# Kernel optimization log

Measured on AMD Instinct MI355X. Metric: run time of the kernel, lower is better.

Reference implementation:

```python
import math
import jax, jax.numpy as jnp
from jax import lax

D_MODEL = 1024
BATCH = 32
SEQ = 256
DEPTH = 4
DEC_BATCH = 8
DEC_SEQ = 4096
PAST_LEN = 256

GRID_W = 64
N_EVEN = (DEPTH + 1) // 2
N_ODD = DEPTH // 2
A_WIDTH = D_MODEL // 2
A_GROUPS = 4
A_CH = A_WIDTH // A_GROUPS
CHUNK = 128
B_WIDTH = D_MODEL // 2
HYENA_ORDER = 2
FILTER_BANDS = 16
FILTER_EMB = 2 * FILTER_BANDS + 1
FILTER_HIDDEN = 64
IN_EVEN = 2 * A_WIDTH + (HYENA_ORDER + 1) * B_WIDTH
MIX_EVEN = A_WIDTH + B_WIDTH
MLA_HEADS = 8
Q_RANK = D_MODEL // 2
KV_RANK = D_MODEL // 4
NOPE_DIM = 128
ROPE_DIM = 64
V_DIM = 128
QK_DIM = NOPE_DIM + ROPE_DIM
ROPE_BASE = 10000.0
Q_BLOCK = 128
D_FF = ((8 * D_MODEL // 3 + 127) // 128) * 128
EPS = 1e-6


def rmsnorm(x, g):
    xf = x.astype(jnp.float32)
    y = xf * lax.rsqrt(jnp.mean(xf * xf, axis=-1, keepdims=True) + EPS)
    return (y * g.astype(jnp.float32)).astype(x.dtype)


def dwconv3(x, w, b):
    xp = jnp.pad(x, ((0, 0), (1, 1), (0, 0)))
    return xp[:, :-2] * w[0] + xp[:, 1:-1] * w[1] + xp[:, 2:] * w[2] + b


def adaln(cond, w, b):
    m = jax.nn.silu(cond) @ w + b
    return jnp.split(m[:, None, :], 6, axis=-1)


def axial_rope(x, seq_len):
    rows = seq_len // GRID_W
    row = jnp.repeat(jnp.arange(rows), GRID_W)
    col = jnp.tile(jnp.arange(GRID_W), rows)
    half = ROPE_DIM // 2
    inv = 1.0 / (ROPE_BASE ** (jnp.arange(0, half, 2, dtype=jnp.float32) / half))

    def rot(xa, pos):
        ang = pos.astype(jnp.float32)[:, None] * inv[None]
        cos = jnp.cos(ang)[None, :, None, :]
        sin = jnp.sin(ang)[None, :, None, :]
        x1, x2 = jnp.split(xa.astype(jnp.float32), 2, axis=-1)
        return jnp.concatenate([x1 * cos - x2 * sin, x2 * cos + x1 * sin], axis=-1)

    xr, xc = jnp.split(x, 2, axis=-1)
    return jnp.concatenate([rot(xr, row), rot(xc, col)], axis=-1).astype(x.dtype)


def rope_heads(x, seq_len):
    return jnp.concatenate([x[..., :NOPE_DIM], axial_rope(x[..., NOPE_DIM:], seq_len)], axis=-1)


def hyena_filters(L, w1, b1, w2, b2, w3, freq, decay):
    f32 = jnp.float32
    t = jnp.arange(L, dtype=f32)
    tn = t / L
    bands = jnp.arange(1, FILTER_BANDS + 1, dtype=f32)
    ang = (2.0 * math.pi) * tn[:, None] * bands[None]
    z = jnp.concatenate([tn[:, None], jnp.sin(ang), jnp.cos(ang)], axis=-1)
    fr = freq.astype(f32)
    h = jnp.sin(fr * (z @ w1.astype(f32) + b1.astype(f32)))
    h = jnp.sin(fr * (h @ w2.astype(f32) + b2.astype(f32)))
    h = (h @ w3.astype(f32)).reshape(L, HYENA_ORDER, B_WIDTH)
    dist = jnp.abs(t - L // 2) / L
    h = h * jnp.exp(-jnp.abs(decay.astype(f32))[None] * dist[:, None, None])
    return h / (jnp.sum(jnp.abs(h), axis=0, keepdims=True) + EPS)


def long_conv(u, h, d):
    L = u.shape[1]
    n = 2 * L
    y = jnp.fft.irfft(jnp.fft.rfft(u, n=n, axis=1) * jnp.fft.rfft(h, n=n, axis=0)[None], n=n, axis=1)
    return y[:, L // 2: L // 2 + L] + u * d.astype(jnp.float32)


def even_mixer(h, P, i):
    B, L, _ = h.shape
    p = h @ P['mix_w_in'][i]
    u, v = jnp.split(jax.nn.gelu(p[..., :2 * A_WIDTH]), 2, axis=-1)
    v = v.reshape(B, L // CHUNK, CHUNK, A_GROUPS, A_CH)
    s = jnp.einsum('gpq,bnqgc->bnpgc', P['sgu_w'][i], v) + P['sgu_b'][i].T[None, None, :, :, None]
    a_out = u * s.reshape(B, L, A_WIDTH)
    xb = dwconv3(p[..., 2 * A_WIDTH:], P['hy_conv_w'][i], P['hy_conv_b'][i]).astype(jnp.float32)
    vb, x1, x2 = jnp.split(xb, 3, axis=-1)
    filt = hyena_filters(L, P['hy_f_w1'][i], P['hy_f_b1'][i], P['hy_f_w2'][i], P['hy_f_b2'][i],
                         P['hy_f_w3'][i], P['hy_f_freq'][i], P['hy_decay'][i])
    d = P['hy_d'][i]
    z = x1 * long_conv(vb, filt[:, 0], d[0])
    z = x2 * long_conv(z, filt[:, 1], d[1])
    return jnp.concatenate([a_out, z.astype(h.dtype)], axis=-1) @ P['mix_w_out'][i]


def mla_queries(h, P, j):
    B, L, _ = h.shape
    q = (rmsnorm(h @ P['mla_w_dq'][j], P['mla_q_norm'][j]) @ P['mla_w_uq'][j]).reshape(B, L, MLA_HEADS, QK_DIM)
    return rmsnorm(q, P['mla_q_head_norm'][j])


def mla_compress(h, P, j):
    dkv = h @ P['mla_w_dkv'][j]
    return rmsnorm(dkv[..., :KV_RANK], P['mla_kv_norm'][j]), dkv[..., KV_RANK:]


def mla_expand(ckv, krope, P, j):
    B, L, _ = ckv.shape
    kv = (ckv @ P['mla_w_ukv'][j]).reshape(B, L, MLA_HEADS, NOPE_DIM + V_DIM)
    k = jnp.concatenate([kv[..., :NOPE_DIM],
                         jnp.broadcast_to(krope[:, :, None, :], (B, L, MLA_HEADS, ROPE_DIM))], axis=-1)
    return rmsnorm(k, P['mla_k_head_norm'][j]), kv[..., NOPE_DIM:]


def block_attention(q, k, v):
    B, Lq, H, Dk = q.shape
    nb = Lq // Q_BLOCK
    scale = 1.0 / math.sqrt(Dk)
    qb = q.reshape(B, nb, Q_BLOCK, H, Dk).transpose(1, 0, 2, 3, 4)

    def one(qblk):
        s = jnp.einsum('bqhd,bkhd->bhqk', qblk, k).astype(jnp.float32) * scale
        pr = jax.nn.softmax(s, axis=-1)
        return jnp.einsum('bhqk,bkhd->bqhd', pr.astype(v.dtype), v)

    out = lax.map(one, qb)
    return out.transpose(1, 0, 2, 3, 4).reshape(B, Lq, H * v.shape[-1])


def conv_ffn(h, P, l):
    up = dwconv3(h @ P['ffn_w_up'][l], P['ffn_conv_w'][l], P['ffn_conv_b'][l])
    g, u = jnp.split(up, 2, axis=-1)
    return (jax.nn.silu(g) * u) @ P['ffn_w_down'][l]


def trunk(x, cond, P, ctx_cache):
    B, L, _ = x.shape
    latent = ctx_cache is not None
    new_ckv = []
    new_kr = []
    for l in range(DEPTH):
        sh1, sc1, g1, sh2, sc2, g2 = adaln(cond, P['ada_w'][l], P['ada_b'][l])
        h = rmsnorm(x, P['norm_g'][l, 0]) * (1.0 + sc1) + sh1
        if l % 2 == 0:
            out = even_mixer(h, P, l // 2)
        else:
            j = l // 2
            q = mla_queries(h, P, j)
            ckv, kr = mla_compress(h, P, j)
            k, v = mla_expand(ckv, kr, P, j)
            if latent:
                q = rope_heads(q, L)
                k = rope_heads(k, L)
                kc, vc = mla_expand(ctx_cache[0][:, j], ctx_cache[1][:, j], P, j)
                k = jnp.concatenate([k, kc], axis=1)
                v = jnp.concatenate([v, vc], axis=1)
            else:
                new_ckv.append(ckv)
                new_kr.append(kr)
            out = block_attention(q, k, v) @ P['mla_w_o'][j]
        x = x + g1 * out
        h = rmsnorm(x, P['norm_g'][l, 1]) * (1.0 + sc2) + sh2
        x = x + g2 * conv_ffn(h, P, l)
    return x, new_ckv, new_kr


def setup_inputs(seed: int = 0) -> dict:
    key = jax.random.key(seed)
    ks = iter(jax.random.split(key, 64))

    def nrm(shape, scale):
        return jax.random.normal(next(ks), shape, jnp.float32) * scale

    def gain(shape):
        return 1.0 + nrm(shape, 0.05)

    D = D_MODEL
    return {
        'x_prompt': nrm((BATCH, SEQ, D), 1.0),
        'x_sample': nrm((DEC_BATCH, DEC_SEQ, D), 1.0),
        'cache_ckv': nrm((DEC_BATCH, N_ODD, PAST_LEN, KV_RANK), 1.0),
        'cache_krope': nrm((DEC_BATCH, N_ODD, PAST_LEN, ROPE_DIM), 1.0),
        'c': nrm((DEC_BATCH, D), 1.0),
        'c_ctx': nrm((D,), 1.0),
        'ada_w': nrm((DEPTH, D, 6 * D), 0.5 * D ** -0.5),
        'ada_b': nrm((DEPTH, 6 * D), 0.02),
        'norm_g': gain((DEPTH, 2, D)),
        'mix_w_in': nrm((N_EVEN, D, IN_EVEN), D ** -0.5),
        'sgu_w': nrm((N_EVEN, A_GROUPS, CHUNK, CHUNK), CHUNK ** -0.5),
        'sgu_b': nrm((N_EVEN, A_GROUPS, CHUNK), 0.02),
        'hy_conv_w': nrm((N_EVEN, 3, (HYENA_ORDER + 1) * B_WIDTH), 3 ** -0.5),
        'hy_conv_b': nrm((N_EVEN, (HYENA_ORDER + 1) * B_WIDTH), 0.02),
        'hy_f_w1': nrm((N_EVEN, FILTER_EMB, FILTER_HIDDEN), FILTER_EMB ** -0.5),
        'hy_f_b1': nrm((N_EVEN, FILTER_HIDDEN), 0.02),
        'hy_f_w2': nrm((N_EVEN, FILTER_HIDDEN, FILTER_HIDDEN), FILTER_HIDDEN ** -0.5),
        'hy_f_b2': nrm((N_EVEN, FILTER_HIDDEN), 0.02),
        'hy_f_w3': nrm((N_EVEN, FILTER_HIDDEN, HYENA_ORDER * B_WIDTH), FILTER_HIDDEN ** -0.5),
        'hy_f_freq': 1.0 + nrm((N_EVEN, FILTER_HIDDEN), 0.1),
        'hy_decay': jax.random.uniform(next(ks), (N_EVEN, HYENA_ORDER, B_WIDTH), jnp.float32, 3.0, 15.0),
        'hy_d': nrm((N_EVEN, HYENA_ORDER, B_WIDTH), 0.1),
        'mix_w_out': nrm((N_EVEN, MIX_EVEN, D), MIX_EVEN ** -0.5),
        'mla_w_dq': nrm((N_ODD, D, Q_RANK), D ** -0.5),
        'mla_q_norm': gain((N_ODD, Q_RANK)),
        'mla_w_uq': nrm((N_ODD, Q_RANK, MLA_HEADS * QK_DIM), Q_RANK ** -0.5),
        'mla_w_dkv': nrm((N_ODD, D, KV_RANK + ROPE_DIM), D ** -0.5),
        'mla_kv_norm': gain((N_ODD, KV_RANK)),
        'mla_w_ukv': nrm((N_ODD, KV_RANK, MLA_HEADS * (NOPE_DIM + V_DIM)), KV_RANK ** -0.5),
        'mla_q_head_norm': gain((N_ODD, QK_DIM)),
        'mla_k_head_norm': gain((N_ODD, QK_DIM)),
        'mla_w_o': nrm((N_ODD, MLA_HEADS * V_DIM, D), (MLA_HEADS * V_DIM) ** -0.5),
        'ffn_w_up': nrm((DEPTH, D, 2 * D_FF), D ** -0.5),
        'ffn_conv_w': nrm((DEPTH, 3, 2 * D_FF), 3 ** -0.5),
        'ffn_conv_b': nrm((DEPTH, 2 * D_FF), 0.02),
        'ffn_w_down': nrm((DEPTH, D_FF, D), D_FF ** -0.5),
    }


def reference(x_prompt, x_sample, cache_ckv, cache_krope, c, c_ctx,
              ada_w, ada_b, norm_g,
              mix_w_in, sgu_w, sgu_b, hy_conv_w, hy_conv_b,
              hy_f_w1, hy_f_b1, hy_f_w2, hy_f_b2, hy_f_w3, hy_f_freq, hy_decay, hy_d, mix_w_out,
              mla_w_dq, mla_q_norm, mla_w_uq, mla_w_dkv, mla_kv_norm, mla_w_ukv,
              mla_q_head_norm, mla_k_head_norm, mla_w_o,
              ffn_w_up, ffn_conv_w, ffn_conv_b, ffn_w_down):
    P = {
        'ada_w': ada_w, 'ada_b': ada_b, 'norm_g': norm_g,
        'mix_w_in': mix_w_in, 'sgu_w': sgu_w, 'sgu_b': sgu_b,
        'hy_conv_w': hy_conv_w, 'hy_conv_b': hy_conv_b,
        'hy_f_w1': hy_f_w1, 'hy_f_b1': hy_f_b1, 'hy_f_w2': hy_f_w2, 'hy_f_b2': hy_f_b2,
        'hy_f_w3': hy_f_w3, 'hy_f_freq': hy_f_freq, 'hy_decay': hy_decay, 'hy_d': hy_d,
        'mix_w_out': mix_w_out,
        'mla_w_dq': mla_w_dq, 'mla_q_norm': mla_q_norm, 'mla_w_uq': mla_w_uq,
        'mla_w_dkv': mla_w_dkv, 'mla_kv_norm': mla_kv_norm, 'mla_w_ukv': mla_w_ukv,
        'mla_q_head_norm': mla_q_head_norm, 'mla_k_head_norm': mla_k_head_norm, 'mla_w_o': mla_w_o,
        'ffn_w_up': ffn_w_up, 'ffn_conv_w': ffn_conv_w, 'ffn_conv_b': ffn_conv_b, 'ffn_w_down': ffn_w_down,
    }
    y_prompt, ckv_list, kr_list = trunk(x_prompt, c_ctx[None, :], P, None)
    new_cache_ckv = jnp.stack(ckv_list, axis=1)
    new_cache_krope = jnp.stack(kr_list, axis=1)
# ... rest of the reference not shown
```

## Files before the change

### kernel.hip

```cpp
#include <hip/hip_runtime.h>
#include <hip/hip_cooperative_groups.h>
#include <cstdio>
namespace cg = cooperative_groups;

typedef unsigned short u16;
using bf16x8 = __attribute__((ext_vector_type(8))) short;
using f32x4 = __attribute__((ext_vector_type(4))) float;
using f32x16 = __attribute__((ext_vector_type(16))) float;
#define DI __device__ __forceinline__

constexpr int T = 40960;
constexpr int TP = 8192;
constexpr int TK = 43008;
constexpr float EPS = 1e-6f;
constexpr size_t LDS_BYTES = 139264;

constexpr size_t OFF_WMIXIN = 0;
constexpr size_t OFF_WMIXOUT = OFF_WMIXIN + (size_t)2 * 2560 * 1024 * 2;
constexpr size_t OFF_WDQKV = OFF_WMIXOUT + (size_t)2 * 1024 * 1024 * 2;
constexpr size_t OFF_WUQ = OFF_WDQKV + (size_t)2 * 1024 * 1024 * 2;
constexpr size_t OFF_WUKV = OFF_WUQ + (size_t)2 * 1536 * 512 * 2;
constexpr size_t OFF_WO = OFF_WUKV + (size_t)2 * 2048 * 256 * 2;
constexpr size_t OFF_WSGU = OFF_WO + (size_t)2 * 1024 * 1024 * 2;
constexpr size_t OFF_WUP = OFF_WSGU + (size_t)2 * 4 * 128 * 128 * 2;
// ... 74 lines not shown
DI unsigned xb_add(unsigned* p, unsigned v) { return __hip_atomic_fetch_add(p, v, __ATOMIC_RELAXED, __HIP_MEMORY_SCOPE_AGENT); }
DI unsigned xb_xcc_id() { return (unsigned)__builtin_amdgcn_s_getreg((3 << 11) | 20) & 0xFu; }
#define XB_SPIN(cond, bar) do { unsigned _sp = 0; while (cond) { __builtin_amdgcn_s_sleep(1); \
    if ((++_sp & 255u) == 0u) { if (xb_ld(&(bar)[XB_TMO])) break; if (_sp > XB_SPIN_CAP) { atomicAdd(&(bar)[XB_TMO], 1u); break; } } } } while (0)
struct XcdBarrier { unsigned* bar; unsigned x; volatile LASB unsigned* st; };
DI XcdBarrier xcd_barrier_post(unsigned* bar, volatile LASB unsigned* st) {
  XcdBarrier b; b.bar = bar; b.x = xb_xcc_id(); b.st = st;
  if (TIDX() == 0) (void)xb_add(&bar[XB_XCNT(b.x)], 1u);
  return b;
}
DI void xcd_barrier_complete(unsigned* bar, unsigned x, unsigned& nloc, unsigned& nx) {
  const unsigned G = gridDim.x;
  unsigned sum, cnt, mine, sp = 0u;
  for (;;) {
    sum = 0u; cnt = 0u; mine = 0u;
#pragma unroll
    for (unsigned j = 0; j < 16; ++j) { const unsigned c = xb_ld(&bar[XB_XCNT(j)]); sum += c; cnt += (c > 0u) ? 1u : 0u; mine = (j == x) ? c : mine; }
    if (sum == G) break;
    __builtin_amdgcn_s_sleep(1);
    if ((++sp & 255u) == 0u) { if (xb_ld(&bar[XB_TMO])) break; if (sp > XB_SPIN_CAP) { atomicAdd(&bar[XB_TMO], 1u); break; } }
  }
  nloc = mine > 0u ? mine : 1u; nx = cnt > 0u ? cnt : 1u;
}
DI void xcd_barrier(const XcdBarrier& b) {
  asm volatile("s_waitcnt vmcnt(0)" ::: "memory");
  __syncthreads();
  if (TIDX() == 0) {
    unsigned* bar = b.bar;
    __builtin_amdgcn_s_waitcnt(0);
    unsigned nloc = b.st[0], nx = b.st[1];
    if (nloc == 0u) { xcd_barrier_complete(bar, b.x, nloc, nx); b.st[0] = nloc; b.st[1] = nx; }
    const unsigned old = xb_add(&bar[XB_XSUB(b.x)], 1u);
    const unsigned gen = old / nloc;
    if (old + 1u == (gen + 1u) * nloc) {
      __builtin_amdgcn_fence(__ATOMIC_RELEASE, "agent");
      asm volatile("s_waitcnt vmcnt(0)" ::: "memory");
      const unsigned og = xb_add(&bar[XB_TOP], 1u);
      const unsigned tg = og / nx;
      if (og + 1u == (tg + 1u) * nx) xb_add(&bar[XB_TOPGEN], 1u);
      else XB_SPIN(xb_ld(&bar[XB_TOPGEN]) == tg, bar);
      __builtin_amdgcn_fence(__ATOMIC_ACQUIRE, "agent");
      xb_add(&bar[XB_XGEN(b.x)], 1u);
      asm volatile("s_waitcnt vmcnt(0)" ::: "memory");
    } else {
      XB_SPIN(xb_ld(&bar[XB_XGEN(b.x)]) == gen, bar);
      __builtin_amdgcn_fence(__ATOMIC_ACQUIRE, "agent");
      asm volatile("s_waitcnt vmcnt(0)" ::: "memory");
    }
  }
  __syncthreads();
}

template <int MODE>
DI int rowmap(int n, int row0) {
  if (MODE == 0) return n + row0;
  return n < 2816 ? (n >> 7) * 256 + (n & 127) : ((n - 2816) >> 7) * 256 + 128 + ((n - 2816) & 127);
}
template <int MODE, int NJ = 4>
DI void convT(const float* __restrict__ src, u16* __restrict__ dst, int K, int N, int row0, char* smem, int& base) {
  u16* tl = (u16*)smem;
  const int tid = TIDX();
  const int nN = N / (64 * NJ), nunits = (K >> 6) * nN;
  for (int u = first_unit(base); u < nunits; u += gridDim.x) {
    const int k0 = (u / nN) << 6, n0 = (u % nN) * (64 * NJ);
    float4 v[2][NJ];
#pragma unroll
    for (int i = 0; i < 2; ++i)
#pragma unroll
      for (int j = 0; j < NJ; ++j)
        v[i][j] = *(const float4*)(src + (size_t)(k0 + (tid >> 4) + 32 * i) * N + n0 + (tid & 15) * 4 + 64 * j);
#pragma unroll
    for (int i = 0; i < 2; ++i)
#pragma unroll
      for (int j = 0; j < NJ; ++j) {
        const int r = (tid >> 4) + 32 * i, c4 = (tid & 15) * 4 + 64 * j;
        tl[(c4 + 0) * 72 + r] = f2bf(v[i][j].x); tl[(c4 + 1) * 72 + r] = f2bf(v[i][j].y);
        tl[(c4 + 2) * 72 + r] = f2bf(v[i][j].z); tl[(c4 + 3) * 72 + r] = f2bf(v[i][j].w);
      }
    __syncthreads();
#pragma unroll
    for (int j = 0; j < NJ; ++j) {
      const int n = (tid >> 3) + 64 * j, kc = (tid & 7) * 8;
      const uint4 o = *(const uint4*)(tl + n * 72 + kc);
      *(uint4*)(dst + (size_t)rowmap<MODE>(n0 + n, row0) * K + k0 + kc) = o;
    }
    __syncthreads();
  }
  base += nunits;
}

DI void convert_ffn_weights(const PV& p, int l, char* smem, int& base) {
  convT<1>(p.in(32) + (size_t)l * 1024 * 5632, (u16*)(p.ws() + OFF_WUP), 1024, 5632, 0, smem, base);
  convT<0>(p.in(35) + (size_t)l * 2816 * 1024, (u16*)(p.ws() + OFF_WDOWN), 2816, 1024, 0, smem, base);
}

DI void phase_prep(const PV& p, char* smem) {
  const int tid = TIDX();
  int base = 0;
  char* ws = p.ws();
  for (int i = 0; i < 2; ++i) {
    convT<0>(p.in(9) + (size_t)i * 1024 * 2560, (u16*)(ws + OFF_WMIXIN) + (size_t)i * 2560 * 1024, 1024, 2560, 0, smem, base);
    convT<0>(p.in(22) + (size_t)i * 1024 * 1024, (u16*)(ws + OFF_WMIXOUT) + (size_t)i * 1024 * 1024, 1024, 1024, 0, smem, base);
    convT<0>(p.in(23) + (size_t)i * 1024 * 512, (u16*)(ws + OFF_WDQKV) + (size_t)i * 1024 * 1024, 1024, 512, 0, smem, base);
    convT<0, 1>(p.in(26) + (size_t)i * 1024 * 320, (u16*)(ws + OFF_WDQKV) + (size_t)i * 1024 * 1024, 1024, 320, 512, smem, base);
    convT<0>(p.in(25) + (size_t)i * 512 * 1536, (u16*)(ws + OFF_WUQ) + (size_t)i * 1536 * 512, 512, 1536, 0, smem, base);
    convT<0>(p.in(28) + (size_t)i * 256 * 2048, (u16*)(ws + OFF_WUKV) + (size_t)i * 2048 * 256, 256, 2048, 0, smem, base);
    convT<0>(p.in(31) + (size_t)i * 1024 * 1024, (u16*)(ws + OFF_WO) + (size_t)i * 1024 * 1024, 1024, 1024, 0, smem, base);
  }
  convert_ffn_weights(p, 0, smem, base);
  {
    const long gtid = (long)blockIdx.x * blockDim.x + tid, gsz = (long)gridDim.x * blockDim.x;
    for (long i = gtid; i < 2 * 192 * 1024; i += gsz) {
      const int j = (int)(i / (192 * 1024)), r = (int)(i % (192 * 1024));
      ((u16*)(ws + OFF_WDQKV))[(size_t)j * 1024 * 1024 + (size_t)832 * 1024 + r] = 0;
    }
    for (long i = gtid; i < 2 * 4 * 128 * 128; i += gsz) ((u16*)(ws + OFF_WSGU))[i] = f2bf(p.in(10)[i]);
    for (long i = gtid; i < 64 * 16; i += gsz) {
      const int pos = (int)(i >> 4), f = (int)(i & 15);
      const float inv = exp2f(-(float)f * (13.287712379549449f / 16.f));
      float sn, cs;
      sincosf((float)pos * inv, &sn, &cs);
      ((float2*)(ws + OFF_ROPE))[i] = make_float2(cs, sn);
    }
  }
  {
    float* sc = (float*)smem;
    float* part = sc + 9 * 1024;
    __syncthreads();
    for (int i = tid; i < 9 * 1024; i += 512) {
      const int r = i >> 10, k = i & 1023;
      const float c = r == 0 ? p.in(5)[k] : p.in(4)[(r - 1) * 1024 + k];
      sc[i] = silu(c);
    }
    __syncthreads();
    float* MOD = (float*)(ws + OFF_MOD);
    const int nunits = 4 * 96;
    for (int u = first_unit(base); u < nunits; u += gridDim.x) {
      const int l = u / 96, n0 = (u % 96) * 64;
      const int col = n0 + (tid & 63), kg = tid >> 6;
      float acc[9];
#pragma unroll
      for (int r = 0; r < 9; ++r) acc[r] = 0.f;
      const float* w = p.in(6) + (size_t)l * 1024 * 6144 + col;
#pragma unroll 16
      for (int k = kg * 128; k < kg * 128 + 128; ++k) {
        const float wv = w[(size_t)k * 6144];
#pragma unroll
        for (int r = 0; r < 9; ++r) acc[r] += sc[r * 1024 + k] * wv;
      }
#pragma unroll
      for (int r = 0; r < 9; ++r) part[(kg * 9 + r) * 64 + (tid & 63)] = acc[r];
      __syncthreads();
      for (int i = tid; i < 576; i += 512) {
        const int r = i >> 6, cc = i & 63;
        float s = p.in(7)[l * 6144 + n0 + cc];
#pragma unroll
        for (int g = 0; g < 8; ++g) s += part[(g * 9 + r) * 64 + cc];
        MOD[(size_t)(l * 9 + r) * 6144 + n0 + cc] = s;
      }
      __syncthreads();
    }
    base += nunits;
  }
  {
    float* zf = (float*)smem;
    float* h1 = zf + 8 * 36;
    float* H2 = (float*)(ws + OFF_H2);
    const int nunits = 2 * 544;
    for (int u = first_unit(base); u < nunits; u += gridDim.x) {
      const int i = u / 544, tg0 = (u % 544) * 8;
      __syncthreads();
      if (tid < 8 * 33) {
        const int tt = tid / 33, e = tid % 33;
        const int tg = tg0 + tt;
        const float L = tg < 256 ? 256.f : 4096.f;
        const float t = tg < 256 ? (float)tg : (float)(tg - 256);
        const float tn = t / L;
        float v;
        if (e == 0) v = tn;
        else if (e <= 16) v = sinf((6.283185307179586f * tn) * (float)e);
        else v = cosf((6.283185307179586f * tn) * (float)(e - 16));
        zf[tt * 36 + e] = v;
      }
      __syncthreads();
      const int tt = tid >> 6, jj = tid & 63;
      const float fr = p.in(19)[i * 64 + jj];
      {
        float a = p.in(15)[i * 64 + jj];
        const float* w1 = p.in(14) + (size_t)i * 33 * 64 + jj;
        for (int e = 0; e < 33; ++e) a += zf[tt * 36 + e] * w1[e * 64];
        h1[tt * 64 + jj] = sinf(fr * a);
      }
      __syncthreads();
      {
        float a = p.in(17)[i * 64 + jj];
        const float* w2 = p.in(16) + (size_t)i * 64 * 64 + jj;
        for (int e = 0; e < 64; ++e) a += h1[tt * 64 + e] * w2[e * 64];
// ... 133 lines not shown
      bf16x8 af[4], bfv[4];
      const int co = ((ks * 4 + fq) ^ (fr & 7)) << 4;
#pragma unroll
      for (int mi = 0; mi < 4; ++mi) af[mi] = *(const bf16x8*)(sa + (wm * 64 + mi * 16 + fr) * 128 + co);
#pragma unroll
      for (int ni = 0; ni < 4; ++ni) bfv[ni] = *(const bf16x8*)(sb + (wn * 64 + ni * 16 + fr) * 128 + co);
#pragma unroll
      for (int mi = 0; mi < 4; ++mi)
#pragma unroll
        for (int ni = 0; ni < 4; ++ni)
          acc[mi][ni] = SWAP ? __builtin_amdgcn_mfma_f32_16x16x32_bf16(bfv[ni], af[mi], acc[mi][ni], 0, 0, 0)
                             : __builtin_amdgcn_mfma_f32_16x16x32_bf16(af[mi], bfv[ni], acc[mi][ni], 0, 0, 0);
    }
    if (more) {
      char* da = smem + ((kt + 1) & 1) * 49152;
#pragma unroll
      for (int i = 0; i < 4; ++i) *(uint4*)(da + soff + i * 8192) = ra[i];
#pragma unroll
      for (int i = 0; i < 2; ++i) *(uint4*)(da + 32768 + soff + i * 8192) = rb[i];
    }
    __syncthreads();
  }
  uint2 pv[4][4];
#pragma unroll
  for (int mi = 0; mi < 4; ++mi)
#pragma unroll
    for (int ni = 0; ni < 4; ++ni) {
      if (SWAP) pv[mi][ni] = pre(m0 + wm * 64 + mi * 16 + fr, n0 + wn * 64 + ni * 16 + fq * 4);
      else pv[mi][ni] = pre(m0 + wm * 64 + mi * 16 + fq * 4, n0 + wn * 64 + ni * 16 + fr);
    }
#pragma unroll
  for (int mi = 0; mi < 4; ++mi)
#pragma unroll
    for (int ni = 0; ni < 4; ++ni) {
      if (SWAP) epi(m0 + wm * 64 + mi * 16 + fr, n0 + wn * 64 + ni * 16 + fq * 4, acc[mi][ni], pv[mi][ni]);
      else epi(m0 + wm * 64 + mi * 16 + fq * 4, n0 + wn * 64 + ni * 16 + fr, acc[mi][ni], pv[mi][ni]);
    }
}

template <class F>
DI void for_tiles(int nM, int nN, int sm, int sn, F f) {
  if (gridDim.x == 256) {
    const int xcd = blockIdx.x & 7, slot = blockIdx.x >> 3;
    const int am = slot % sm, bn = slot / sm;
    const int nSN = (nN + sn - 1) / sn, nS = (nM / sm) * nSN;
    for (int st = xcd; st < nS; st += 8) {
      const int tm = (st / nSN) * sm + am, tn = (st % nSN) * sn + bn;
      if (tn < nN) f(tm, tn);
    }
  } else {
    for (int t = blockIdx.x; t < nM * nN; t += gridDim.x) f(t / nN, t % nN);
  }
}


#define LAS __attribute__((address_space(3)))
constexpr int G8_HTB = 128 * 64 * 2;
DI int g8_lds_byte(int r, int c) { const int st = (r >> 4) * 2 + (c >> 5), rr = r & 15, cc = c & 31, ob = rr * 64 + cc * 2; return st * 1024 + (ob ^ (((ob >> 9) & 1) << 5)); }
DI void g8_stage_rc(int b, int& R, int& C) { const int st = b / 1024, sb = b % 1024, swz = sb ^ (((sb >> 9) & 1) << 5); R = (st >> 1) * 16 + swz / 64; C = (st & 1) * 32 + (swz % 64) / 2; }
template <int NM, int NN, int NN1, int SM1, int SN1, int SM2, int SN2>
struct TileSched {
  static constexpr int nSN1 = NN1 / SN1, nS1 = (NM / SM1) * nSN1, nSN2 = (NN - NN1) / SN2, nS2 = (NM / SM2) * nSN2, nT = NM * NN;
  int c;
  DI void init() { c = blockIdx.x; }
  DI bool next(int i, int& pm, int& pn) const {
    if (gridDim.x == 256) {
      const int xcd = c & 7, slot = c >> 3;
      int st = xcd + 8 * i;
      if (st < nS1) { pm = (st / nSN1) * SM1 + slot % SM1; pn = (st % nSN1) * SN1 + slot / SM1; return true; }
      st -= nS1;
      if (nS2 == 0 || st >= nS2) return false;
      pm = (st / (nSN2 > 0 ? nSN2 : 1)) * SM2 + slot % SM2; pn = NN1 + (st % (nSN2 > 0 ? nSN2 : 1)) * SN2 + slot / SM2; return true;
    }
    const int L = i * (int)gridDim.x + c; if (L >= nT) return false; pm = L / NN; pn = L % NN; return true;
  }
};
template <bool ABLK = false, int SWM = 0, class Sched, class Epi>
DI void gemm8(char* smem, const u16* A, const u16* Bt, int K, const Sched& S, const Epi& E) {
  LAS unsigned char* lds = (LAS unsigned char*)smem;
  const int tid = TIDX(), wid = __builtin_amdgcn_readfirstlane(tid >> 6), lane = tid & 63, wr = wid >> 2, wc = wid & 3, fr = lane & 15, fq = lane >> 4;
  const int nt = K / 64;
  unsigned voff[2], voffA[2];
#pragma unroll
  for (int i = 0; i < 2; ++i) { int R, C; g8_stage_rc(tid * 16 + i * 8192, R, C); voff[i] = (unsigned)(R * K + C) * 2u; voffA[i] = ABLK ? (unsigned)(R * 64 + C) * 2u : voff[i]; }
  const size_t kstep = 128, hstep = (size_t)128 * K * 2, tstep = 2 * hstep;
  const size_t kstepA = ABLK ? 32768 : kstep, hstepA = ABLK ? 16384 : hstep;
  const unsigned ldsw = (unsigned)wid * 1024u;
  const int aoff = g8_lds_byte(wr * 64 + fr, fq * 8), boff = g8_lds_byte(wc * 32 + fr, fq * 8);
#define G8_SA(b, h) (((b) * 2 + (h)) * G8_HTB)
#define G8_SB(b, h) ((4 + (b) * 2 + (h)) * G8_HTB)
#define G8_STAGE(bufoff, gbase) do { _Pragma("unroll") for (int _i = 0; _i < 2; ++_i) \
    __builtin_amdgcn_global_load_lds((const unsigned*)((const char*)(gbase) + voff[_i]), (LAS unsigned*)(lds + (bufoff) + ldsw + _i * 8192), 16, 0, 0); } while (0)
#define G8_STAGEA(bufoff, gbase) do { _Pragma("unroll") for (int _i = 0; _i < 2; ++_i) \
    __builtin_amdgcn_global_load_lds((const unsigned*)((const char*)(gbase) + voffA[_i]), (LAS unsigned*)(lds + (bufoff) + ldsw + _i * 8192), 16, 0, 0); } while (0)
#define G8_LDA(dst, b, h) do { _Pragma("unroll") for (int m = 0; m < 4; ++m) _Pragma("unroll") for (int k = 0; k < 2; ++k) dst[m][k] = *(const LAS bf16x8*)(lds + G8_SA(b, h) + aoff + m * 2048 + k * 1024); } while (0)
#define G8_LDB(dst, b, h) do { _Pragma("unroll") for (int n = 0; n < 2; ++n) _Pragma("unroll") for (int k = 0; k < 2; ++k) dst[n][k] = *(const LAS bf16x8*)(lds + G8_SB(b, h) + boff + n * 2048 + k * 1024); } while (0)
#define G8_MMA(ai, bj, At_, Bt_) do { __builtin_amdgcn_s_setprio(1); _Pragma("unroll") for (int m = 0; m < 4; ++m) _Pragma("unroll") for (int n = 0; n < 2; ++n) _Pragma("unroll") for (int k = 0; k < 2; ++k) \
    acc[ai][bj][m][n] = SWM == 2 ? __builtin_amdgcn_mfma_f32_16x16x32_bf16(At_[m][k], Bt_[n][k], acc[ai][bj][m][n], 0, 0, 0) \
                                 : __builtin_amdgcn_mfma_f32_16x16x32_bf16(Bt_[n][k], At_[m][k], acc[ai][bj][m][n], 0, 0, 0); __builtin_amdgcn_s_setprio(0); } while (0)
#define G8_WAIT_V(n) asm volatile("s_waitcnt vmcnt(" #n ")" ::: "memory")
#define G8_WAIT_L(n) asm volatile("s_waitcnt lgkmcnt(" #n ")" ::: "memory")
#define G8_BAR __builtin_amdgcn_s_barrier()
#define G8_SCHED __builtin_amdgcn_sched_barrier(0)
  int cpm, cpn, npm = 0, npn = 0, ui = 0;
  if (!S.next(0, cpm, cpn)) return;
  f32x4 acc[2][2][4][2];
#pragma unroll
  for (int a = 0; a < 2; ++a)
#pragma unroll
    for (int b = 0; b < 2; ++b)
#pragma unroll
      for (int m = 0; m < 4; ++m)
#pragma unroll
        for (int n = 0; n < 2; ++n) acc[a][b][m][n] = f32x4{0.f, 0.f, 0.f, 0.f};
  bf16x8 At[4][2], B0[2][2], B1[2][2];
  const char* cA = (const char*)A + (size_t)cpm * tstep; const char* cB = (const char*)Bt + (size_t)cpn * tstep;
  G8_STAGE(G8_SB(0, 0), cB); G8_STAGEA(G8_SA(0, 0), cA); G8_STAGE(G8_SB(0, 1), cB + hstep); G8_STAGEA(G8_SA(0, 1), cA + hstepA);
  if (wr == 1) G8_BAR;
  G8_WAIT_V(4); G8_BAR;
  G8_STAGE(G8_SB(1, 0), cB + kstep); G8_STAGEA(G8_SA(1, 0), cA + kstepA); G8_STAGE(G8_SB(1, 1), cB + hstep + kstep);
  G8_WAIT_V(6); G8_BAR;
  for (;;) {
    const bool has_next = S.next(ui + 1, npm, npn);
    const char* nA = has_next ? (const char*)A + (size_t)npm * tstep : cA; const char* nB = has_next ? (const char*)Bt + (size_t)npn * tstep : cB;
#pragma unroll 1
    for (int t = 0; t < nt; t += 2) {
      const bool last = (t == nt - 2);
      const char* a1 = cA + (size_t)(t + 1) * kstepA;
      const char* a2 = last ? nA : cA + (size_t)(t + 2) * kstepA; const char* b2 = last ? nB : cB + (size_t)(t + 2) * kstep;
      const char* a3 = a2 + kstepA; const char* b3 = b2 + kstep;
      G8_LDB(B0, 0, 0); G8_SCHED; G8_LDA(At, 0, 0); G8_STAGEA(G8_SA(1, 1), a1 + hstepA);
      G8_WAIT_L(8); G8_BAR; G8_WAIT_L(0); G8_MMA(0, 0, At, B0); G8_BAR; G8_SCHED;
      G8_LDB(B1, 0, 1); G8_STAGE(G8_SB(0, 0), b2);
      G8_BAR; G8_WAIT_L(0); G8_MMA(0, 1, At, B1); G8_BAR;
      G8_LDA(At, 0, 1); G8_STAGEA(G8_SA(0, 0), a2);
      G8_BAR; G8_WAIT_L(0); G8_MMA(1, 0, At, B0); G8_BAR; G8_SCHED;
      G8_STAGE(G8_SB(0, 1), b2 + hstep);
      G8_WAIT_V(6); G8_BAR; G8_MMA(1, 1, At, B1); G8_BAR;
      G8_LDB(B0, 1, 0); G8_SCHED; G8_LDA(At, 1, 0); G8_STAGEA(G8_SA(0, 1), a2 + hstepA);
      G8_WAIT_L(8); G8_BAR; G8_WAIT_L(0); G8_MMA(0, 0, At, B0); G8_BAR; G8_SCHED;
      G8_LDB(B1, 1, 1); G8_STAGE(G8_SB(1, 0), b3);
      G8_BAR; G8_WAIT_L(0); G8_MMA(0, 1, At, B1); G8_BAR;
      G8_LDA(At, 1, 1); G8_STAGEA(G8_SA(1, 0), a3);
      G8_BAR; G8_WAIT_L(0); G8_MMA(1, 0, At, B0); G8_BAR; G8_SCHED;
      G8_STAGE(G8_SB(1, 1), b3 + hstep);
      G8_WAIT_V(6); G8_BAR; G8_MMA(1, 1, At, B1); G8_BAR;
    }
    { const int t2 = TIDX(), w2 = __builtin_amdgcn_readfirstlane(t2 >> 6), l2 = t2 & 63; E(acc, cpm, cpn, w2 >> 2, w2 & 3, l2 & 15, l2 >> 4); }
    if (!has_next) break;
#pragma unroll
    for (int a = 0; a < 2; ++a)
#pragma unroll
      for (int b = 0; b < 2; ++b)
#pragma unroll
        for (int m = 0; m < 4; ++m)
#pragma unroll
          for (int n = 0; n < 2; ++n) acc[a][b][m][n] = f32x4{0.f, 0.f, 0.f, 0.f};
    cpm = npm; cpn = npn; cA = nA; cB = nB; ++ui;
  }
  G8_WAIT_V(0);
  if (wr == 0) G8_BAR;
  G8_BAR;
#undef G8_SA
#undef G8_SB
#undef G8_STAGE
#undef G8_STAGEA
#undef G8_LDA
#undef G8_LDB
#undef G8_MMA
#undef G8_WAIT_V
#undef G8_WAIT_L
#undef G8_BAR
#undef G8_SCHED
}
template <bool ABLK, class Epi>
DI void gemm_half(char* smem, const u16* A, const u16* Bt, int K, int pm, int pn, int nh, const Epi& E) {
  LAS unsigned char* lds = (LAS unsigned char*)smem;
  const int tid = TIDX(), wid = __builtin_amdgcn_readfirstlane(tid >> 6), lane = tid & 63, wr = wid >> 2, wc = wid & 3, fr = lane & 15, fq = lane >> 4;
  const int nt = K / 64;
  unsigned voff[2], voffA[2];
#pragma unroll
  for (int i = 0; i < 2; ++i) { int R, C; g8_stage_rc(tid * 16 + i * 8192, R, C); voff[i] = (unsigned)(R * K + C) * 2u; voffA[i] = ABLK ? (unsigned)(R * 64 + C) * 2u : voff[i]; }
  const size_t kstep = 128, hstep = (size_t)128 * K * 2, tstep = 2 * hstep;
  const size_t kstepA = ABLK ? 32768 : kstep, hstepA = ABLK ? 16384 : hstep;
  const unsigned ldsw = (unsigned)wid * 1024u;
  const int aoff = g8_lds_byte(wr * 64 + fr, fq * 8), boff = g8_lds_byte(wc * 32 + fr, fq * 8);
  const char* cA = (const char*)A + (size_t)pm * tstep;
  const char* cB = (const char*)Bt + (size_t)pn * tstep + (size_t)nh * hstep;
#define GH_STAGE(s_, kt_) do { _Pragma("unroll") for (int _i = 0; _i < 2; ++_i) { \
    __builtin_amdgcn_global_load_lds((const unsigned*)(cB + (size_t)(kt_) * kstep + voff[_i]), (LAS unsigned*)(lds + (s_) * 49152 + ldsw + _i * 8192), 16, 0, 0); \
    __builtin_amdgcn_global_load_lds((const unsigned*)(cA + (size_t)(kt_) * kstepA + voffA[_i]), (LAS unsigned*)(lds + (s_) * 49152 + 16384 + ldsw + _i * 8192), 16, 0, 0); \
    __builtin_amdgcn_global_load_lds((const unsigned*)(cA + hstepA + (size_t)(kt_) * kstepA + voffA[_i]), (LAS unsigned*)(lds + (s_) * 49152 + 32768 + ldsw + _i * 8192), 16, 0, 0); } } while (0)
  f32x4 acc[2][4][2];
#pragma unroll
  for (int a = 0; a < 2; ++a)
#pragma unroll
    for (int m = 0; m < 4; ++m)
#pragma unroll
      for (int n = 0; n < 2; ++n) acc[a][m][n] = f32x4{0.f, 0.f, 0.f, 0.f};
  __syncthreads();
  GH_STAGE(0, 0);
  asm volatile("s_waitcnt vmcnt(0)" ::: "memory");
  __syncthreads();
#pragma unroll 1
  for (int kt = 0; kt < nt; ++kt) {
    if (kt + 1 < nt) GH_STAGE((kt + 1) & 1, kt + 1);
    const LAS unsigned char* base = lds + (kt & 1) * 49152;
    bf16x8 B0[2][2];
#pragma unroll
    for (int n = 0; n < 2; ++n)
#pragma unroll
      for (int k = 0; k < 2; ++k) B0[n][k] = *(const LAS bf16x8*)(base + boff + n * 2048 + k * 1024);
#pragma unroll
    for (int ai = 0; ai < 2; ++ai) {
      bf16x8 At[4][2];
#pragma unroll
      for (int m = 0; m < 4; ++m)
#pragma unroll
        for (int k = 0; k < 2; ++k) At[m][k] = *(const LAS bf16x8*)(base + 16384 + ai * 16384 + aoff + m * 2048 + k * 1024);
#pragma unroll
      for (int m = 0; m < 4; ++m)
#pragma unroll
        for (int n = 0; n < 2; ++n)
#pragma unroll
          for (int k = 0; k < 2; ++k) acc[ai][m][n] = __builtin_amdgcn_mfma_f32_16x16x32_bf16(B0[n][k], At[m][k], acc[ai][m][n], 0, 0, 0);
    }
    asm volatile("s_waitcnt vmcnt(0)" ::: "memory");
    __syncthreads();
  }
#undef GH_STAGE
  E(acc, pm, pn, nh, wr, wc, fr, fq);
}

template <class F> struct ElemEpi {
  F f;
  DI void operator()(const f32x4 (&acc)[2][2][4][2], int pm, int pn, int wr, int wc, int fr, int fq) const {
    const int row0 = pm * 256 + wr * 64 + fr, col0 = pn * 256 + wc * 32 + 4 * fq;
#pragma unroll
    for (int ai = 0; ai < 2; ++ai)
#pragma unroll
      for (int m = 0; m < 4; ++m)
#pragma unroll
        for (int bj = 0; bj < 2; ++bj)
#pragma unroll
          for (int n = 0; n < 2; ++n) f(row0 + ai * 128 + m * 16, col0 + bj * 128 + n * 16, acc[ai][bj][m][n]);
  }
};
template <class F> DI ElemEpi<F> make_epi(F f) { return ElemEpi<F>{f}; }
template <int NM, int NN, int NN1, int SM1, int SN1, int SM2, int SN2, class F>
DI void gemm8_job(char* smem, const u16* A, const u16* Bt, int K, F f) {
  TileSched<NM, NN, NN1, SM1, SN1, SM2, SN2> S; S.init();
  gemm8(smem, A, Bt, K, S, make_epi(f));
}

struct EpiMixU {
  u16* MIX;
  DI void operator()(const f32x4 (&acc)[2][2][4][2], int pm, int pn, int wr, int wc, int fr, int fq) const {
    const int row0 = pm * 256 + wr * 64 + fr, col0 = pn * 256 + wc * 32 + 4 * fq;
#pragma unroll
    for (int ai = 0; ai < 2; ++ai)
#pragma unroll
      for (int m = 0; m < 4; ++m)
#pragma unroll
        for (int bj = 0; bj < 2; ++bj)
#pragma unroll
          for (int n = 0; n < 2; ++n) {
            const f32x4 v = acc[ai][bj][m][n];
// ... 306 lines not shown
    const float* xb = lx == 0 ? (rowt < TP ? x0 + (size_t)rowt * 1024 : x1 + (size_t)(rowt - TP) * 1024) : X + (size_t)rowt * 1024;
    float4 g[2];
#pragma unroll
    for (int n = 0; n < 2; ++n) g[n] = *(const float4*)(gr + n * 16);
#pragma unroll
    for (int ai = 0; ai < 2; ++ai) {
      float4 xo[4][2];
#pragma unroll
      for (int m = 0; m < 4; ++m)
#pragma unroll
        for (int n = 0; n < 2; ++n) xo[m][n] = *(const float4*)(xb + (size_t)(wr * 64 + fr + ai * 128 + m * 16) * 1024 + col0 + n * 16);
#pragma unroll
      for (int m = 0; m < 4; ++m)
#pragma unroll
        for (int n = 0; n < 2; ++n) {
          const f32x4 v = acc[ai][m][n];
          const float4 x = xo[m][n], gg = g[n];
          float4 o; o.x = x.x + gg.x * v[0]; o.y = x.y + gg.y * v[1]; o.z = x.z + gg.z * v[2]; o.w = x.w + gg.w * v[3];
          *(float4*)(X + (size_t)(rowt + wr * 64 + fr + ai * 128 + m * 16) * 1024 + col0 + n * 16) = o;
        }
    }
  }
};
struct ResidSched2 {
  int c;
  DI void init() { c = blockIdx.x; }
  DI bool next(int i, int& pm, int& pn) const {
    if (gridDim.x == 256) {
      const int st = (c & 7) + 8 * i;
      if (st >= 16) return false;
      pm = st * 8 + ((c >> 3) & 7); pn = c >> 6; return true;
    }
    const int L = i * (int)gridDim.x + c; if (L >= 640) return false; pm = L >> 2; pn = L & 3; return true;
  }
};
DI void phase_resid_gemm(const PV& p, int l, int lx, const u16* A, int K, const u16* W, int goff, char* smem) {
  EpiResid E;
  E.X = p.out(); E.x0 = p.in(0); E.x1 = p.in(1); E.gate = (const float*)(p.ws() + OFF_MOD) + (size_t)l * 9 * 6144 + goff; E.lx = lx;
  ResidSched2 S; S.init();
  if (K == 2816) gemm8<true>(smem, A, W, K, S, E);
  else gemm8<false>(smem, A, W, K, S, E);
  if (gridDim.x == 256) {
    EpiResidHalf EH; EH.X = E.X; EH.x0 = E.x0; EH.x1 = E.x1; EH.gate = E.gate; EH.lx = lx;
    const int xcd = blockIdx.x & 7, slot = blockIdx.x >> 3;
    const int st = 16 + (xcd >> 1), ti = (xcd & 1) * 16 + (slot >> 1), nh = slot & 1;
    const int pm = st * 8 + (ti & 7), pn = ti >> 3;
    if (K == 2816) gemm_half<true>(smem, A, W, K, pm, pn, nh, EH);
    else gemm_half<false>(smem, A, W, K, pm, pn, nh, EH);
  }
}

DI void phase_dqkv(const PV& p, int j, char* smem) {
  const u16* H = (const u16*)(p.ws() + OFF_A + A_H);
  const u16* W = (const u16*)(p.ws() + OFF_WDQKV) + (size_t)j * 1024 * 1024;
  u16* DQKV = (u16*)(p.ws() + OFF_B + B_DQKV);
  u16* KR = (u16*)(p.ws() + OFF_KR);
  float* okr = p.out() + 46137344;
  auto epi = [=](int m, int n, f32x4 v) {
    if (n < 832) {
      const uint2 pk = pack4(v[0], v[1], v[2], v[3]);
      *(uint2*)(DQKV + (size_t)m * 896 + n) = pk;
      if (n >= 768) {
        const int e = n - 768;
        *(uint2*)(KR + (size_t)m * 64 + e) = pk;
        if (m < TP) {
          float4 o; o.x = v[0]; o.y = v[1]; o.z = v[2]; o.w = v[3];
          *(float4*)(okr + ((size_t)((m >> 8) * 2 + j) * 256 + (m & 255)) * 64 + e) = o;
        }
      }
    }
  };
  gemm8_job<160, 4, 4, 8, 4, 32, 1>(smem, H, W, 1024, epi);
}

DI void phase_mla_norms(const PV& p, int j) {
  const int tid_ = TIDX(); const int lane = tid_ & 63, wid = tid_ >> 6;
  const u16* DQKV = (const u16*)(p.ws() + OFF_B + B_DQKV);
  u16* QN = (u16*)(p.ws() + OFF_A + A_QN);
  u16* CKV = (u16*)(p.ws() + OFF_A + A_CKV);
  u16* KR = (u16*)(p.ws() + OFF_KR);
  float* ockv = p.out() + 41943040;
  const float* qn = p.in(24) + j * 512;
  const float* kvn = p.in(27) + j * 256;
  for (int t = blockIdx.x * 8 + wid; t < TK; t += gridDim.x * 8) {
    if (t < T) {
      const u16* row = DQKV + (size_t)t * 896;
      const uint4 a = *(const uint4*)(row + lane * 8);
      float q[8] = {lo16(a.x), hi16(a.x), lo16(a.y), hi16(a.y), lo16(a.z), hi16(a.z), lo16(a.w), hi16(a.w)};
      float ss = 0.f;
#pragma unroll
      for (int k = 0; k < 8; ++k) ss += q[k] * q[k];
      ss = wave_sum(ss, lane);
      const float r = rsqrtf(ss * (1.f / 512.f) + EPS);
      const float4 g0 = *(const float4*)(qn + lane * 8), g1 = *(const float4*)(qn + lane * 8 + 4);
      uint4 o;
      o.x = pack2(q[0] * r * g0.x, q[1] * r * g0.y); o.y = pack2(q[2] * r * g0.z, q[3] * r * g0.w);
      o.z = pack2(q[4] * r * g1.x, q[5] * r * g1.y); o.w = pack2(q[6] * r * g1.z, q[7] * r * g1.w);
      *(uint4*)(QN + (size_t)t * 512 + lane * 8) = o;
      const uint2 b = *(const uint2*)(row + 512 + lane * 4);
      float kv[4] = {lo16(b.x), hi16(b.x), lo16(b.y), hi16(b.y)};
      float s2 = kv[0] * kv[0] + kv[1] * kv[1] + kv[2] * kv[2] + kv[3] * kv[3];
      s2 = wave_sum(s2, lane);
      const float r2 = rsqrtf(s2 * (1.f / 256.f) + EPS);
      const float4 g2 = *(const float4*)(kvn + lane * 4);
      float4 o2; o2.x = kv[0] * r2 * g2.x; o2.y = kv[1] * r2 * g2.y; o2.z = kv[2] * r2 * g2.z; o2.w = kv[3] * r2 * g2.w;
      *(uint2*)(CKV + (size_t)t * 256 + lane * 4) = pack4(o2.x, o2.y, o2.z, o2.w);
      if (t < TP) *(float4*)(ockv + ((size_t)((t >> 8) * 2 + j) * 256 + (t & 255)) * 256 + lane * 4) = o2;
    } else {
      const int pp = t - T, b = pp >> 8, s = pp & 255;
      const float4 v = *(const float4*)(p.in(2) + ((size_t)(b * 2 + j) * 256 + s) * 256 + lane * 4);
      *(uint2*)(CKV + (size_t)t * 256 + lane * 4) = pack4(v.x, v.y, v.z, v.w);
      if (lane < 16) {
        const float4 w = *(const float4*)(p.in(3) + ((size_t)(b * 2 + j) * 256 + s) * 64 + lane * 4);
        *(uint2*)(KR + (size_t)t * 64 + lane * 4) = pack4(w.x, w.y, w.z, w.w);
      }
    }
  }
}

DI size_t vt_off(int m, int h, int d) {
  if (m < TP) return ((size_t)((m >> 8) * 8 + h) * 128 + d) * 256 + (m & 255);
  if (m < T) { const int mm = m - TP; return VT_SAMPLE_OFF + ((size_t)((mm >> 12) * 8 + h) * 128 + d) * 4352 + (mm & 4095); }
  const int mm = m - T;
  return VT_SAMPLE_OFF + ((size_t)((mm >> 8) * 8 + h) * 128 + d) * 4352 + 4096 + (mm & 255);
}
struct EpiKV {
  u16* Kb; u16* Vt;
  DI void operator()(const f32x4 (&acc)[2][2][4][2], int pm, int pn, int wr, int wc, int fr, int fq) const {
    const int h = pn;
    const int rowt = pm * 256;
    const unsigned ls = rowt < TP ? 256u : 4352u;
    unsigned vbase;
    if (rowt < TP) vbase = (unsigned)(((rowt >> 8) * 8 + h) * 128) * 256u;
    else if (rowt < T) { const int mm = rowt - TP; vbase = (unsigned)VT_SAMPLE_OFF + (unsigned)(((mm >> 12) * 8 + h) * 128) * 4352u + (unsigned)(mm & 4095); }
    else { const int mm = rowt - T; vbase = (unsigned)VT_SAMPLE_OFF + (unsigned)(((mm >> 8) * 8 + h) * 128) * 4352u + 4096u + (unsigned)(mm & 255); }
    const unsigned dcol = (unsigned)(wc * 32 + 4 * fq);
#pragma unroll
    for (int ai = 0; ai < 2; ++ai)
#pragma unroll
      for (int m = 0; m < 4; ++m) {
        const int rl = ai * 128 + wr * 64 + m * 16 + fr;
        const unsigned ko = (unsigned)((rowt + rl) * 8 + h) * 192u + dcol;
        const unsigned frp = (unsigned)((fr & 3) | ((fr & 4) << 1) | ((fr & 8) >> 1));
        const unsigned vo = vbase + (unsigned)(rl & ~15) + frp + dcol * ls;
#pragma unroll
        for (int n = 0; n < 2; ++n) {
          const f32x4 k = acc[ai][0][m][n], v = acc[ai][1][m][n];
          *(uint2*)(Kb + (ko + n * 16)) = pack4(k[0], k[1], k[2], k[3]);
          const unsigned p01 = pack2(v[0], v[1]), p23 = pack2(v[2], v[3]);
          const unsigned vq = vo + (unsigned)(n * 16) * ls;
          Vt[vq] = (u16)p01; Vt[vq + ls] = (u16)(p01 >> 16); Vt[vq + 2 * ls] = (u16)p23; Vt[vq + 3 * ls] = (u16)(p23 >> 16);
        }
      }
  }
};
DI void phase_uq_ukv(const PV& p, int j, char* smem) {
  const u16* QN = (const u16*)(p.ws() + OFF_A + A_QN);
  const u16* CKV = (const u16*)(p.ws() + OFF_A + A_CKV);
  const u16* WQ = (const u16*)(p.ws() + OFF_WUQ) + (size_t)j * 1536 * 512;
  const u16* WKV = (const u16*)(p.ws() + OFF_WUKV) + (size_t)j * 2048 * 256;
  u16* Q = (u16*)(p.ws() + OFF_B + B_Q);
  u16* Kb = (u16*)(p.ws() + OFF_B + B_K);
  u16* Vt = (u16*)(p.ws() + OFF_B + B_V);
  auto epiq = [=](int m, int n, f32x4 v) { *(uint2*)(Q + (size_t)m * 1536 + n) = pack4(v[0], v[1], v[2], v[3]); };
  gemm8_job<160, 6, 4, 8, 4, 16, 2>(smem, QN, WQ, 512, epiq);
  EpiKV E; E.Kb = Kb; E.Vt = Vt;
  TileSched<168, 8, 8, 8, 4, 32, 1> S; S.init();
  gemm8(smem, CKV, WKV, 256, S, E);
}

DI void phase_finalize(const PV& p, int j) {
  const int tid_ = TIDX(); const int lane = tid_ & 63, wid = tid_ >> 6;
  const int h = lane >> 3, l8 = lane & 7;
  u16* Q = (u16*)(p.ws() + OFF_B + B_Q);
  u16* Kb = (u16*)(p.ws() + OFF_B + B_K);
  const u16* KR = (const u16*)(p.ws() + OFF_KR);
  const float2* ROPE = (const float2*)(p.ws() + OFF_ROPE);
  const float* qhn = p.in(29) + j * 192;
  const float* khn = p.in(30) + j * 192;
  const float QSCALE = 1.4426950408889634f * 0.07216878364870322f;
  const int stride = gridDim.x * 8;
  for (int u0 = T + blockIdx.x * 8 + wid; u0 < T + TK; u0 += 2 * stride) {
    uint4 raw[2][3];
    u16* basep[2];
#pragma unroll
    for (int w = 0; w < 2; ++w) {
      const int u = u0 + w * stride;
      if (u < T + TK) {
        const bool isq = u < T;
        const int t = isq ? u : u - T;
        u16* base = isq ? Q + (size_t)t * 1536 + h * 192 : Kb + ((size_t)t * 8 + h) * 192;
        basep[w] = base;
#pragma unroll
        for (int k = 0; k < 3; ++k) {
          const u16* src = (!isq && k == 2) ? KR + (size_t)t * 64 + 8 * l8 : base + 8 * (l8 + 8 * k);
          raw[w][k] = *(const uint4*)src;
        }
// ... 427 lines not shown
```

Baseline: 8.063 ms.

## Store transposed weights in 256x64 tiles and batch MLA norm row loads

The bf16 weight conversion now writes the B operand in a blocked 256-row by 64-column tile layout. The gemm8 kernels' B staging offsets and strides are changed to match, so each k-step fetches one contiguous tile instead of strided rows. The zero-padding of the DQKV weight rows uses the same blocked indexing. Separately, the MLA norm phase loads two rows per wave before processing them, so more memory loads are in flight. All B-operand consumers must agree on the new layout; any GEMM reading these weights with the old indexing would silently produce wrong results.

```diff
diff --git a/kernel.hip b/kernel.hip
--- a/kernel.hip
+++ b/kernel.hip
@@ -180,7 +180,8 @@
     for (int j = 0; j < NJ; ++j) {
       const int n = (tid >> 3) + 64 * j, kc = (tid & 7) * 8;
       const uint4 o = *(const uint4*)(tl + n * 72 + kc);
-      *(uint4*)(dst + (size_t)rowmap<MODE>(n0 + n, row0) * K + k0 + kc) = o;
+      { const int rr = rowmap<MODE>(n0 + n, row0);
+        *(uint4*)(dst + (size_t)(rr >> 8) * 256 * K + (size_t)(k0 >> 6) * (256 * 64) + (rr & 255) * 64 + kc) = o; }
     }
     __syncthreads();
   }
@@ -209,8 +210,8 @@
   {
     const long gtid = (long)blockIdx.x * blockDim.x + tid, gsz = (long)gridDim.x * blockDim.x;
     for (long i = gtid; i < 2 * 192 * 1024; i += gsz) {
-      const int j = (int)(i / (192 * 1024)), r = (int)(i % (192 * 1024));
-      ((u16*)(ws + OFF_WDQKV))[(size_t)j * 1024 * 1024 + (size_t)832 * 1024 + r] = 0;
+      const int j = (int)(i / (192 * 1024)), rem = (int)(i % (192 * 1024)), rr = 832 + (rem >> 10), k = rem & 1023;
+      ((u16*)(ws + OFF_WDQKV))[(size_t)j * 1024 * 1024 + (size_t)(rr >> 8) * 256 * 1024 + (size_t)(k >> 6) * (256 * 64) + (rr & 255) * 64 + (k & 63)] = 0;
     }
     for (long i = gtid; i < 2 * 4 * 128 * 128; i += gsz) ((u16*)(ws + OFF_WSGU))[i] = f2bf(p.in(10)[i]);
     for (long i = gtid; i < 64 * 16; i += gsz) {
@@ -510,9 +511,9 @@
   const int nt = K / 64;
   unsigned voff[2], voffA[2];
 #pragma unroll
-  for (int i = 0; i < 2; ++i) { int R, C; g8_stage_rc(tid * 16 + i * 8192, R, C); voff[i] = (unsigned)(R * K + C) * 2u; voffA[i] = ABLK ? (unsigned)(R * 64 + C) * 2u : voff[i]; }
-  const size_t kstep = 128, hstep = (size_t)128 * K * 2, tstep = 2 * hstep;
-  const size_t kstepA = ABLK ? 32768 : kstep, hstepA = ABLK ? 16384 : hstep;
+  for (int i = 0; i < 2; ++i) { int R, C; g8_stage_rc(tid * 16 + i * 8192, R, C); voff[i] = (unsigned)(R * 64 + C) * 2u; voffA[i] = ABLK ? voff[i] : (unsigned)(R * K + C) * 2u; }
+  const size_t kstep = 32768, hstep = 16384, tstep = (size_t)256 * K * 2;
+  const size_t kstepA = ABLK ? 32768 : 128, hstepA = ABLK ? 16384 : (size_t)128 * K * 2;
   const unsigned ldsw = (unsigned)wid * 1024u;
   const int aoff = g8_lds_byte(wr * 64 + fr, fq * 8), boff = g8_lds_byte(wc * 32 + fr, fq * 8);
 #define G8_SA(b, h) (((b) * 2 + (h)) * G8_HTB)
@@ -608,9 +609,9 @@
   const int nt = K / 64;
   unsigned voff[2], voffA[2];
 #pragma unroll
-  for (int i = 0; i < 2; ++i) { int R, C; g8_stage_rc(tid * 16 + i * 8192, R, C); voff[i] = (unsigned)(R * K + C) * 2u; voffA[i] = ABLK ? (unsigned)(R * 64 + C) * 2u : voff[i]; }
-  const size_t kstep = 128, hstep = (size_t)128 * K * 2, tstep = 2 * hstep;
-  const size_t kstepA = ABLK ? 32768 : kstep, hstepA = ABLK ? 16384 : hstep;
+  for (int i = 0; i < 2; ++i) { int R, C; g8_stage_rc(tid * 16 + i * 8192, R, C); voff[i] = (unsigned)(R * 64 + C) * 2u; voffA[i] = ABLK ? voff[i] : (unsigned)(R * K + C) * 2u; }
+  const size_t kstep = 32768, hstep = 16384, tstep = (size_t)256 * K * 2;
+  const size_t kstepA = ABLK ? 32768 : 128, hstepA = ABLK ? 16384 : (size_t)128 * K * 2;
   const unsigned ldsw = (unsigned)wid * 1024u;
   const int aoff = g8_lds_byte(wr * 64 + fr, fq * 8), boff = g8_lds_byte(wc * 32 + fr, fq * 8);
   const char* cA = (const char*)A + (size_t)pm * tstep;
@@ -1083,37 +1084,51 @@
   float* ockv = p.out() + 41943040;
   const float* qn = p.in(24) + j * 512;
   const float* kvn = p.in(27) + j * 256;
-  for (int t = blockIdx.x * 8 + wid; t < TK; t += gridDim.x * 8) {
-    if (t < T) {
-      const u16* row = DQKV + (size_t)t * 896;
-      const uint4 a = *(const uint4*)(row + lane * 8);
-      float q[8] = {lo16(a.x), hi16(a.x), lo16(a.y), hi16(a.y), lo16(a.z), hi16(a.z), lo16(a.w), hi16(a.w)};
-      float ss = 0.f;
-#pragma unroll
-      for (int k = 0; k < 8; ++k) ss += q[k] * q[k];
-      ss = wave_sum(ss, lane);
-      const float r = rsqrtf(ss * (1.f / 512.f) + EPS);
-      const float4 g0 = *(const float4*)(qn + lane * 8), g1 = *(const float4*)(qn + lane * 8 + 4);
-      uint4 o;
-      o.x = pack2(q[0] * r * g0.x, q[1] * r * g0.y); o.y = pack2(q[2] * r * g0.z, q[3] * r * g0.w);
-      o.z = pack2(q[4] * r * g1.x, q[5] * r * g1.y); o.w = pack2(q[6] * r * g1.z, q[7] * r * g1.w);
-      *(uint4*)(QN + (size_t)t * 512 + lane * 8) = o;
-      const uint2 b = *(const uint2*)(row + 512 + lane * 4);
-      float kv[4] = {lo16(b.x), hi16(b.x), lo16(b.y), hi16(b.y)};
-      float s2 = kv[0] * kv[0] + kv[1] * kv[1] + kv[2] * kv[2] + kv[3] * kv[3];
-      s2 = wave_sum(s2, lane);
-      const float r2 = rsqrtf(s2 * (1.f / 256.f) + EPS);
-      const float4 g2 = *(const float4*)(kvn + lane * 4);
-      float4 o2; o2.x = kv[0] * r2 * g2.x; o2.y = kv[1] * r2 * g2.y; o2.z = kv[2] * r2 * g2.z; o2.w = kv[3] * r2 * g2.w;
-      *(uint2*)(CKV + (size_t)t * 256 + lane * 4) = pack4(o2.x, o2.y, o2.z, o2.w);
-      if (t < TP) *(float4*)(ockv + ((size_t)((t >> 8) * 2 + j) * 256 + (t & 255)) * 256 + lane * 4) = o2;
-    } else {
-      const int pp = t - T, b = pp >> 8, s = pp & 255;
-      const float4 v = *(const float4*)(p.in(2) + ((size_t)(b * 2 + j) * 256 + s) * 256 + lane * 4);
-      *(uint2*)(CKV + (size_t)t * 256 + lane * 4) = pack4(v.x, v.y, v.z, v.w);
-      if (lane < 16) {
-        const float4 w = *(const float4*)(p.in(3) + ((size_t)(b * 2 + j) * 256 + s) * 64 + lane * 4);
-        *(uint2*)(KR + (size_t)t * 64 + lane * 4) = pack4(w.x, w.y, w.z, w.w);
+  const int stride = gridDim.x * 8;
+  for (int t0 = blockIdx.x * 8 + wid; t0 < TK; t0 += 2 * stride) {
+    uint4 ra[2]; uint2 rb[2];
+#pragma unroll
+    for (int w = 0; w < 2; ++w) {
+      const int t = t0 + w * stride;
+      if (t < T) {
+        const u16* row = DQKV + (size_t)t * 896;
+        ra[w] = *(const uint4*)(row + lane * 8);
+        rb[w] = *(const uint2*)(row + 512 + lane * 4);
+      }
+    }
+#pragma unroll
+    for (int w = 0; w < 2; ++w) {
+      const int t = t0 + w * stride;
+      if (t < T) {
+        const uint4 a = ra[w];
+        float q[8] = {lo16(a.x), hi16(a.x), lo16(a.y), hi16(a.y), lo16(a.z), hi16(a.z), lo16(a.w), hi16(a.w)};
+        float ss = 0.f;
+#pragma unroll
+        for (int k = 0; k < 8; ++k) ss += q[k] * q[k];
+        ss = wave_sum(ss, lane);
+        const float r = rsqrtf(ss * (1.f / 512.f) + EPS);
+        const float4 g0 = *(const float4*)(qn + lane * 8), g1 = *(const float4*)(qn + lane * 8 + 4);
+        uint4 o;
+        o.x = pack2(q[0] * r * g0.x, q[1] * r * g0.y); o.y = pack2(q[2] * r * g0.z, q[3] * r * g0.w);
+        o.z = pack2(q[4] * r * g1.x, q[5] * r * g1.y); o.w = pack2(q[6] * r * g1.z, q[7] * r * g1.w);
+        *(uint4*)(QN + (size_t)t * 512 + lane * 8) = o;
+        const uint2 b = rb[w];
+        float kv[4] = {lo16(b.x), hi16(b.x), lo16(b.y), hi16(b.y)};
+        float s2 = kv[0] * kv[0] + kv[1] * kv[1] + kv[2] * kv[2] + kv[3] * kv[3];
+        s2 = wave_sum(s2, lane);
+        const float r2 = rsqrtf(s2 * (1.f / 256.f) + EPS);
+        const float4 g2 = *(const float4*)(kvn + lane * 4);
+        float4 o2; o2.x = kv[0] * r2 * g2.x; o2.y = kv[1] * r2 * g2.y; o2.z = kv[2] * r2 * g2.z; o2.w = kv[3] * r2 * g2.w;
+        *(uint2*)(CKV + (size_t)t * 256 + lane * 4) = pack4(o2.x, o2.y, o2.z, o2.w);
+        if (t < TP) *(float4*)(ockv + ((size_t)((t >> 8) * 2 + j) * 256 + (t & 255)) * 256 + lane * 4) = o2;
+      } else if (t < TK) {
+        const int pp = t - T, b = pp >> 8, sidx = pp & 255;
+        const float4 v = *(const float4*)(p.in(2) + ((size_t)(b * 2 + j) * 256 + sidx) * 256 + lane * 4);
+        *(uint2*)(CKV + (size_t)t * 256 + lane * 4) = pack4(v.x, v.y, v.z, v.w);
+        if (lane < 16) {
+          const float4 w4 = *(const float4*)(p.in(3) + ((size_t)(b * 2 + j) * 256 + sidx) * 64 + lane * 4);
+          *(uint2*)(KR + (size_t)t * 64 + lane * 4) = pack4(w4.x, w4.y, w4.z, w4.w);
+        }
       }
     }
   }
```

Result: no change. 8.052 ms (-0.1%).
